# Optimization experiments

Hardware: AMD Instinct MI355X
Metric: run time of the kernel (lower is better)

## Reference

```python
"""Hybrid decoder layer (Hymba-style parallel head groups).

One trunk layer:
  h  = RMSNorm(x)
  z  = h @ W_in  (one combined projection; columns split between the two mixers)
  A  = causal sliding-window GQA (window 128) with ALiBi bias and per-head sinks
  R  = RWKV-7 time mixing (token-shift lerp, data-dependent decay, generalised delta-rule state)
  x  = x + concat([A, R]) @ W_out
  x  = x + relu(RMSNorm(x) @ W_up)^2 @ W_down
Then a final RMSNorm.

Inputs: x (BATCH, SEQ, D_MODEL) float32 plus per-layer parameters stacked on a leading DEPTH axis.
Output: (BATCH, SEQ, D_MODEL).
"""
import jax, jax.numpy as jnp
from jax import lax

D_MODEL = 1024
BATCH = 16
SEQ = 4096
DEPTH = 1

HEAD_DIM = 64
N_ATTN_HEADS = 8
N_KV_HEADS = 2
GQA_GROUP = N_ATTN_HEADS // N_KV_HEADS
ATTN_WIDTH = N_ATTN_HEADS * HEAD_DIM
KV_WIDTH = N_KV_HEADS * HEAD_DIM
N_RWKV_HEADS = 8
RWKV_WIDTH = N_RWKV_HEADS * HEAD_DIM
MIX_WIDTH = ATTN_WIDTH + RWKV_WIDTH
WINDOW = 128
BLOCK = 128
DECAY_LORA = 64
ICLR_LORA = 64
GATE_LORA = 128
RWKV_SHIFT_WIDTH = 3 * RWKV_WIDTH + DECAY_LORA + ICLR_LORA + GATE_LORA
IN_WIDTH = ATTN_WIDTH + 2 * KV_WIDTH + RWKV_SHIFT_WIDTH
D_FF = 4 * D_MODEL
RMS_EPS = 1e-6
GN_EPS = 64e-5
L2_EPS = 1e-12
NEG_INF = -1e30


def rms_norm(x, g):
    xf = x.astype(jnp.float32)
    y = xf * lax.rsqrt(jnp.mean(xf * xf, axis=-1, keepdims=True) + RMS_EPS)
    return (y * g.astype(jnp.float32)).astype(x.dtype)


def alibi_slopes():
    h = jnp.arange(1, N_ATTN_HEADS + 1, dtype=jnp.float32)
    return jnp.exp2(-8.0 * h / N_ATTN_HEADS)


def sliding_window_attention(q, k, v, sinks):
    B, T = q.shape[0], q.shape[1]
    nb = T // BLOCK
    qb = q.reshape(B, nb, BLOCK, N_KV_HEADS, GQA_GROUP, HEAD_DIM)

    def band(t):
        tp = jnp.pad(t, ((0, 0), (BLOCK, 0), (0, 0), (0, 0)))
        tp = tp.reshape(B, nb + 1, BLOCK, N_KV_HEADS, HEAD_DIM)
        return jnp.concatenate([tp[:, :-1], tp[:, 1:]], axis=2)

    kb, vb = band(k), band(v)
    s = jnp.einsum('bnqkgd,bnskd->bnkgqs', qb, kb).astype(jnp.float32) * (HEAD_DIM ** -0.5)
    qi = jnp.arange(BLOCK)[:, None]
    kj = jnp.arange(2 * BLOCK)[None, :]
    dist = qi - kj + BLOCK
    bias = -alibi_slopes().reshape(N_KV_HEADS, GQA_GROUP, 1, 1) * dist.astype(jnp.float32)
    key_pos = jnp.arange(nb)[:, None] * BLOCK + jnp.arange(2 * BLOCK)[None, :] - BLOCK
    valid = ((dist >= 0) & (dist < WINDOW))[None] & (key_pos >= 0)[:, None, :]
    s = jnp.where(valid[None, :, None, None], s + bias, NEG_INF)
    sink = sinks.astype(jnp.float32).reshape(1, 1, N_KV_HEADS, GQA_GROUP, 1, 1)
    m = jnp.maximum(jnp.max(s, axis=-1, keepdims=True), sink)
    e = jnp.exp(s - m)
    p = e / (jnp.sum(e, axis=-1, keepdims=True) + jnp.exp(sink - m))
    o = jnp.einsum('bnkgqs,bnskd->bnqkgd', p.astype(vb.dtype), vb)
    return o.reshape(B, T, ATTN_WIDTH)


def rwkv7_recurrence(r, w, k, v, a, b):
    B, _, H, N = r.shape

    def step(S, inp):
        rt, wt, kt, vt, at, bt = inp
        sa = jnp.einsum('bhij,bhj->bhi', S, at)
        S = S * wt[:, :, None, :] + sa[..., None] * bt[:, :, None, :] + vt[..., None] * kt[:, :, None, :]
        return S, jnp.einsum('bhij,bhj->bhi', S, rt)

    xs = tuple(jnp.moveaxis(t, 1, 0) for t in (r, w, k, v, a, b))
    S0 = jnp.zeros((B, H, N, N), jnp.float32)
    _, y = lax.scan(step, S0, xs)
    return jnp.moveaxis(y, 0, 1)


def rwkv7_time_mix(xr, xk, xv, xw, xa, xg, w0, w2, a0, a2, g2, k_k, k_a, r_k, ln_w, ln_b):
    out_dtype = xr.dtype
    f = lambda t: t.astype(jnp.float32)
    xr, xk, xv, xw, xa, xg = f(xr), f(xk), f(xv), f(xw), f(xa), f(xg)
    B, T, _ = xr.shape
    heads = lambda t: t.reshape(B, T, N_RWKV_HEADS, HEAD_DIM)
    w_log = -jax.nn.softplus(-(f(w0) + jnp.tanh(xw) @ f(w2))) - 0.5
    decay = jnp.exp(-jnp.exp(w_log))
    a = jax.nn.sigmoid(f(a0) + xa @ f(a2))
    g = jax.nn.sigmoid(xg) @ f(g2)
    kk = heads(xk * f(k_k))
    kk = kk / jnp.maximum(jnp.sqrt(jnp.sum(kk * kk, axis=-1, keepdims=True)), L2_EPS)
    k = xk * (1.0 + (a - 1.0) * f(k_a))
    r_h, k_h, v_h, a_h = heads(xr), heads(k), heads(xv), heads(a)
    y = rwkv7_recurrence(r_h, heads(decay), k_h, v_h, -kk, kk * a_h)
    mu = jnp.mean(y, axis=-1, keepdims=True)
    var = jnp.mean(jnp.square(y - mu), axis=-1, keepdims=True)
    y = ((y - mu) * lax.rsqrt(var + GN_EPS)).reshape(B, T, RWKV_WIDTH) * f(ln_w) + f(ln_b)
    bonus = jnp.sum(r_h * k_h * f(r_k).reshape(N_RWKV_HEADS, HEAD_DIM), axis=-1, keepdims=True) * v_h
    y = (y + bonus.reshape(B, T, RWKV_WIDTH)) * g
    return y.astype(out_dtype)


def setup_inputs(seed: int = 0) -> dict:
    key = jax.random.key(seed)
    ks = jax.random.split(key, 20)
    f32 = jnp.float32
    L = DEPTH

    def nrm(k, shape, scale):
        return jax.random.normal(k, shape, f32) * scale

    return {
        'x': nrm(ks[0], (BATCH, SEQ, D_MODEL), 1.0),
        'attn_norm_g': 1.0 + nrm(ks[1], (L, D_MODEL), 0.02),
        'w_in': nrm(ks[2], (L, D_MODEL, IN_WIDTH), D_MODEL ** -0.5),
        'attn_sinks': nrm(ks[3], (L, N_ATTN_HEADS), 1.0),
        'rwkv_mu': jax.random.uniform(ks[4], (L, RWKV_SHIFT_WIDTH), f32),
        'w0': jax.random.uniform(ks[5], (L, RWKV_WIDTH), f32, -4.0, 0.0),
        'w2': nrm(ks[6], (L, DECAY_LORA, RWKV_WIDTH), 0.5 * DECAY_LORA ** -0.5),
        'a0': nrm(ks[7], (L, RWKV_WIDTH), 0.1),
        'a2': nrm(ks[8], (L, ICLR_LORA, RWKV_WIDTH), ICLR_LORA ** -0.5),
        'g2': nrm(ks[9], (L, GATE_LORA, RWKV_WIDTH), GATE_LORA ** -0.5),
        'k_k': 0.85 + nrm(ks[10], (L, RWKV_WIDTH), 0.02),
        'k_a': 1.0 + nrm(ks[11], (L, RWKV_WIDTH), 0.02),
        'r_k': nrm(ks[12], (L, RWKV_WIDTH), 0.1),
        'ln_x_w': 1.0 + nrm(ks[13], (L, RWKV_WIDTH), 0.02),
        'ln_x_b': nrm(ks[14], (L, RWKV_WIDTH), 0.02),
        'w_out': nrm(ks[15], (L, MIX_WIDTH, D_MODEL), MIX_WIDTH ** -0.5),
        'mlp_norm_g': 1.0 + nrm(ks[16], (L, D_MODEL), 0.02),
        'w_up': nrm(ks[17], (L, D_MODEL, D_FF), D_MODEL ** -0.5),
        'w_down': nrm(ks[18], (L, D_FF, D_MODEL), D_FF ** -0.5),
        'final_norm_g': 1.0 + nrm(ks[19], (D_MODEL,), 0.02),
    }


def reference(x, attn_norm_g, w_in, attn_sinks, rwkv_mu, w0, w2, a0, a2, g2, k_k, k_a, r_k,
              ln_x_w, ln_x_b, w_out, mlp_norm_g, w_up, w_down, final_norm_g):
    B, T, _ = x.shape
    c1 = ATTN_WIDTH
    c2 = c1 + KV_WIDTH
    c3 = c2 + KV_WIDTH
    r1 = RWKV_WIDTH
    r2 = 2 * RWKV_WIDTH
    r3 = 3 * RWKV_WIDTH
    r4 = r3 + DECAY_LORA
    r5 = r4 + ICLR_LORA
    for l in range(DEPTH):
        h = rms_norm(x, attn_norm_g[l])
        z = h @ w_in[l]
        q = z[..., :c1].reshape(B, T, N_ATTN_HEADS, HEAD_DIM)
        ka = z[..., c1:c2].reshape(B, T, N_KV_HEADS, HEAD_DIM)
        va = z[..., c2:c3].reshape(B, T, N_KV_HEADS, HEAD_DIM)
        attn_out = sliding_window_attention(q, ka, va, attn_sinks[l])
        zr = z[..., c3:]
        zr_prev = jnp.pad(zr, ((0, 0), (1, 0), (0, 0)))[:, :-1]
        zs = zr + (zr_prev - zr) * rwkv_mu[l]
        rwkv_out = rwkv7_time_mix(zs[..., :r1], zs[..., r1:r2], zs[..., r2:r3],
                                  zs[..., r3:r4], zs[..., r4:r5], zs[..., r5:],
                                  w0[l], w2[l], a0[l], a2[l], g2[l], k_k[l], k_a[l], r_k[l],
                                  ln_x_w[l], ln_x_b[l])
        x = x + jnp.concatenate([attn_out, rwkv_out], axis=-1) @ w_out[l]
        h = rms_norm(x, mlp_norm_g[l])
        x = x + jnp.square(jax.nn.relu(h @ w_up[l])) @ w_down[l]
    return rms_norm(x, final_norm_g)
```

## Files before the change

### kernel.hip

```cpp
#include <hip/hip_runtime.h>
#include <hip/hip_cooperative_groups.h>
#include <cstdio>
#include <cstdint>
namespace cg = cooperative_groups;
namespace pg8 {
#define PG8_LAS __attribute__((address_space(3)))
typedef unsigned short bf16_t;
typedef short bf16x8 __attribute__((ext_vector_type(8)));
typedef float f32x4 __attribute__((ext_vector_type(4)));
typedef unsigned u32x4 __attribute__((ext_vector_type(4)));
constexpr int BM = 256, BK = 64, HALF = 128, HTB = HALF * BK * 2  , STAGE_BYTES = 8 * HTB, NXCD = 8, WGM = 8;

__host__ __device__ __forceinline__ int lds_byte(int r, int c) { const int st = (r >> 4) * 2 + (c >> 5), rr = r & 15, cc = c & 31, ob = rr * 64 + cc * 2; return st * 1024 + (ob ^ (((ob >> 9) & 1) << 5)); }
__host__ __device__ __forceinline__ void stage_rc(int b, int& R, int& C) { const int st = b / 1024, sb = b % 1024, swz = sb ^ (((sb >> 9) & 1) << 5); R = (st >> 1) * 16 + swz / 64; C = (st & 1) * 32 + (swz % 64) / 2; }
__host__ __device__ __forceinline__ int perm32(int rho) { const int n = rho >> 4, i = rho & 15; return 8 * (i >> 2) + 4 * n + (i & 3); }

struct Unit { int pm, pn; };
struct Gemm { const bf16_t* A; const bf16_t* Bt; int M, N, K; };

struct StaticOrder {
    int nM, nN, nwg, G, c;
    __host__ __device__ void init(int M, int N, int G_, int c_) { nM = M / BM; nN = N / BM; nwg = nM * nN; G = G_; c = c_; }
    __host__ __device__ bool next(int i, Unit& u) const {
        const long L = (long)i * G + c; if (L >= nwg) return false;
// ... 102 lines not shown
        if (wr == 1) PG8_BAR;
        PG8_WAIT_V(2); PG8_BAR;
        PG8_STAGE(PG8_SB(1, 0), cB + kstep, voffB); PG8_STAGE(PG8_SA(1, 0), cA + kstep, voffA); PG8_STAGE(PG8_SB(1, 1), cB + hstep + kstep, voffB);
        PG8_WAIT_V(6); PG8_BAR;
    } else {
        PG8_STAGE(PG8_SB(0, 0), cB, voffB); PG8_STAGE(PG8_SA(0, 0), cA, voffA); PG8_STAGE(PG8_SB(0, 1), cB + hstep, voffB); PG8_STAGE(PG8_SA(0, 1), cA + hstep, voffA);
        if (wr == 1) PG8_BAR;
        PG8_WAIT_V(4); PG8_BAR;
        PG8_STAGE(PG8_SB(1, 0), cB + kstep, voffB); PG8_STAGE(PG8_SA(1, 0), cA + kstep, voffA); PG8_STAGE(PG8_SB(1, 1), cB + hstep + kstep, voffB);
        PG8_WAIT_V(6); PG8_BAR;
    }
    for (;;) {
        const bool has_next = S.next(ui + 1, nxt);
        const char* nA = has_next ? (const char*)g.A + (size_t)nxt.pm * tstep : cA; const char* nB = has_next ? (const char*)g.Bt + (size_t)nxt.pn * tstep : cB;
#pragma nounroll
        for (int t = 0; t < nt; t += 2) {
            const bool last = (t == nt - 2);
            const char* a1 = cA + (size_t)(t + 1) * kstep;
            const char* a2 = last ? nA : cA + (size_t)(t + 2) * kstep; const char* b2 = last ? nB : cB + (size_t)(t + 2) * kstep;
            const char* a3 = a2 + kstep; const char* b3 = b2 + kstep;
            if (last && has_next) S.a_ready(nxt);
            if constexpr (SP2) {
            PG8_LDB(B0, 0, 0); PG8_LDB(B1, 0, 1); PG8_SCHED; PG8_LDA(At, 0, 0); PG8_STAGE(PG8_SA(1, 1), a1 + hstep, voffA);
            PG8_WAIT_V(8); PG8_WAIT_L(0); PG8_BAR; PG8_MMA(0, 0, At, B0); PG8_MMA(0, 1, At, B1); PG8_BAR; PG8_SCHED;
            PG8_LDA(At, 0, 1); PG8_STAGE(PG8_SB(0, 0), b2, voffB); PG8_STAGE(PG8_SB(0, 1), b2 + hstep, voffB); PG8_STAGE(PG8_SA(0, 0), a2, voffA);
            PG8_WAIT_V(8); PG8_WAIT_L(0); PG8_BAR; PG8_MMA(1, 0, At, B0); PG8_MMA(1, 1, At, B1); PG8_BAR; PG8_SCHED;
            PG8_LDB(B0, 1, 0); PG8_LDB(B1, 1, 1); PG8_SCHED; PG8_LDA(At, 1, 0); PG8_STAGE(PG8_SA(0, 1), a2 + hstep, voffA);
            PG8_WAIT_V(8); PG8_WAIT_L(0); PG8_BAR; PG8_MMA(0, 0, At, B0); PG8_MMA(0, 1, At, B1); PG8_BAR; PG8_SCHED;
            PG8_LDA(At, 1, 1); PG8_STAGE(PG8_SB(1, 0), b3, voffB); PG8_STAGE(PG8_SB(1, 1), b3 + hstep, voffB); PG8_STAGE(PG8_SA(1, 0), a3, voffA);
            PG8_WAIT_V(8); PG8_WAIT_L(0); PG8_BAR; PG8_MMA(1, 0, At, B0); PG8_MMA(1, 1, At, B1); PG8_BAR; PG8_SCHED;
            } else {
            PG8_LDB(B0, 0, 0); PG8_SCHED; PG8_LDA(At, 0, 0); PG8_STAGE(PG8_SA(1, 1), a1 + hstep, voffA);
            PG8_WAIT_L(8); PG8_BAR; PG8_WAIT_L(0); PG8_MMA(0, 0, At, B0); PG8_BAR; PG8_SCHED;
            PG8_LDB(B1, 0, 1); PG8_STAGE(PG8_SB(0, 0), b2, voffB);
            PG8_BAR; PG8_WAIT_L(0); PG8_MMA(0, 1, At, B1); PG8_BAR;
            PG8_LDA(At, 0, 1); PG8_STAGE(PG8_SA(0, 0), a2, voffA);
            PG8_BAR; PG8_WAIT_L(0); PG8_MMA(1, 0, At, B0); PG8_BAR; PG8_SCHED;
            PG8_STAGE(PG8_SB(0, 1), b2 + hstep, voffB);
            PG8_WAIT_V(6); PG8_BAR; PG8_MMA(1, 1, At, B1); PG8_BAR;
            PG8_LDB(B0, 1, 0); PG8_SCHED; PG8_LDA(At, 1, 0); PG8_STAGE(PG8_SA(0, 1), a2 + hstep, voffA);
            PG8_WAIT_L(8); PG8_BAR; PG8_WAIT_L(0); PG8_MMA(0, 0, At, B0); PG8_BAR; PG8_SCHED;
            PG8_LDB(B1, 1, 1); PG8_STAGE(PG8_SB(1, 0), b3, voffB);
            PG8_BAR; PG8_WAIT_L(0); PG8_MMA(0, 1, At, B1); PG8_BAR;
            PG8_LDA(At, 1, 1); PG8_STAGE(PG8_SA(1, 0), a3, voffA);
            PG8_BAR; PG8_WAIT_L(0); PG8_MMA(1, 0, At, B0); PG8_BAR; PG8_SCHED;
            PG8_STAGE(PG8_SB(1, 1), b3 + hstep, voffB);
            PG8_WAIT_V(6); PG8_BAR; PG8_MMA(1, 1, At, B1); PG8_BAR;
            }
        }
        if constexpr (ALIGN_EPI) { if (wr == 0) PG8_BAR; }
        if constexpr (!Epi::AFTER_DRAIN) { E(acc, cur, wr, wc, fr, fq); S.done(cur); }
        if (!has_next) break;
#pragma unroll
        for (int a = 0; a < 2; ++a)
#pragma unroll
            for (int b = 0; b < 2; ++b)
#pragma unroll
                for (int m = 0; m < 4; ++m)
#pragma unroll
                    for (int n = 0; n < 2; ++n) acc[a][b][m][n] = (f32x4){0.f, 0.f, 0.f, 0.f};
        cur = nxt; cA = nA; cB = nB; ++ui;
        if constexpr (ALIGN_EPI) { if (wr == 1) PG8_BAR; }
    }
    PG8_WAIT_V(0);
    if constexpr (!ALIGN_EPI) { if (wr == 0) PG8_BAR; }
    PG8_BAR;
    if constexpr (Epi::AFTER_DRAIN) { E.fused(acc, cur, wr, wc, fr, fq, lds, wid, lane); S.done(cur); }
#undef PG8_SA
#undef PG8_SB
#undef PG8_STAGE
#undef PG8_LDA
#undef PG8_LDB
#undef PG8_MMA
#undef PG8_WAIT_V
#undef PG8_WAIT_L
#undef PG8_BAR
#undef PG8_SCHED
}
}
#ifndef REP_SCAN
#define REP_SCAN 1
#endif
#ifndef REP_ATTN
#define REP_ATTN 1
#endif
#ifndef REP_HELP
#define REP_HELP 1
#endif
#ifndef REP_P4
#define REP_P4 1
#endif
#ifndef REP_P1
#define REP_P1 1
#endif
#ifndef REP_P2
#define REP_P2 1
#endif
#ifndef REP_CHAIN
#define REP_CHAIN 1
#endif
#ifndef PG8_SP2
#define PG8_SP2 true
#endif
#ifndef PG8_ALIGN
#define PG8_ALIGN true
#endif
constexpr int NWAVES = 8;
constexpr int BATCH = 16, T = 4096, D = 1024, M = BATCH * T;
constexpr int INW = 2560, FF = 4096, NLORA = 1536, KLORA = 256;
constexpr int ZR0 = 768;
constexpr float RMS_EPS = 1e-6f, GN_EPS = 64e-5f;
constexpr size_t MiB = 1u << 20;
constexpr size_t WS_WIN = 2 * MiB, WS_WOUT = 8 * MiB, WS_WUP = 10 * MiB, WS_WDOWN = 18 * MiB, WS_BL = 26 * MiB;
constexpr size_t WS_MIX = 32 * MiB, WS_XN = 160 * MiB, WS_Z = 288 * MiB, WS_ALORA = 608 * MiB, WS_LORA = 640 * MiB, WS_H = 288 * MiB, WS_PB = 832 * MiB, WS_QB = 896 * MiB, WS_END = 960 * MiB;
constexpr int LDS_BYTES = 147456;

#define GAS __attribute__((address_space(1)))
#define LAS __attribute__((address_space(3)))
typedef unsigned short bf16;
typedef unsigned v4u __attribute__((ext_vector_type(4)));
typedef unsigned v2u __attribute__((ext_vector_type(2)));
typedef float f32x4 __attribute__((ext_vector_type(4)));
typedef float f32x2 __attribute__((ext_vector_type(2)));
typedef float f32x16 __attribute__((ext_vector_type(16)));
typedef short bf16x8 __attribute__((ext_vector_type(8)));
typedef short s16x4 __attribute__((ext_vector_type(4)));
#define LDS_WAIT() asm volatile("s_waitcnt lgkmcnt(0)" ::: "memory")
#define VM_WAIT() asm volatile("s_waitcnt vmcnt(0)" ::: "memory")
typedef __bf16 bf16x2_t __attribute__((ext_vector_type(2)));
__device__ __forceinline__ unsigned f2bf(float f) { return (unsigned)__builtin_bit_cast(unsigned short, (__bf16)f); }
__device__ __forceinline__ unsigned pk2(float lo, float hi) { const bf16x2_t v = __builtin_convertvector((f32x2){lo, hi}, bf16x2_t); return __builtin_bit_cast(unsigned, v); }
__device__ __forceinline__ float bf2f(unsigned short b) { return __builtin_bit_cast(float, (unsigned)b << 16); }
__device__ __forceinline__ float bflo(unsigned w) { return __builtin_bit_cast(float, w << 16); }
__device__ __forceinline__ float bfhi(unsigned w) { return __builtin_bit_cast(float, w & 0xffff0000u); }
__device__ __forceinline__ float wave_sum(float v) {
#pragma unroll
    for (int o = 1; o < 64; o <<= 1) v += __shfl_xor(v, o);
    return v;
}
template <int CTRL, int RM = 0xF> __device__ __forceinline__ float dppf(float v) { return __builtin_bit_cast(float, __builtin_amdgcn_update_dpp(0, __builtin_bit_cast(int, v), CTRL, RM, 0xF, true)); }
__device__ __forceinline__ float red16(float v) { v += dppf<0xB1>(v); v += dppf<0x4E>(v); v += dppf<0x141>(v); v += dppf<0x140>(v); return v; }
__device__ __forceinline__ float red4(float v) { v += dppf<0xB1>(v); v += dppf<0x4E>(v); return v; }
__device__ __forceinline__ float red8(float v) { v += dppf<0xB1>(v); v += dppf<0x4E>(v); v += dppf<0x141>(v); return v; }
__device__ __forceinline__ float wsum(float v) {
    v += dppf<0xB1>(v); v += dppf<0x4E>(v); v += dppf<0x141>(v); v += dppf<0x140>(v);
    v += dppf<0x142, 0xA>(v); v += dppf<0x143, 0xC>(v);
    return __builtin_bit_cast(float, __builtin_amdgcn_readlane(__builtin_bit_cast(int, v), 63));
}
__device__ __forceinline__ float sigmoidf_(float x) { return __builtin_amdgcn_rcpf(1.0f + __expf(-x)); }
#define WG_BAR_LDS() do { asm volatile("s_waitcnt lgkmcnt(0)" ::: "memory"); __builtin_amdgcn_s_barrier(); asm volatile("" ::: "memory"); } while (0)
__device__ __forceinline__ void wg_global_sync() { VM_WAIT(); __syncthreads(); __builtin_amdgcn_fence(__ATOMIC_ACQUIRE, "agent"); VM_WAIT(); }

struct Args { const float* in[20]; float* out; unsigned char* ws; };
__device__ __forceinline__ void team_barrier(unsigned* cnt, unsigned np) {
    VM_WAIT(); __syncthreads();
    if (threadIdx.x == 0) {
        __builtin_amdgcn_fence(__ATOMIC_RELEASE, "agent"); VM_WAIT();
        __hip_atomic_fetch_add(cnt, 1u, __ATOMIC_RELAXED, __HIP_MEMORY_SCOPE_AGENT);
        unsigned sp = 0;
        while (__hip_atomic_load(cnt, __ATOMIC_RELAXED, __HIP_MEMORY_SCOPE_AGENT) < np) { __builtin_amdgcn_s_sleep(2); if (++sp > (1u << 22)) break; }
        __builtin_amdgcn_fence(__ATOMIC_ACQUIRE, "agent"); VM_WAIT();
    }
    __syncthreads();
}
__device__ __forceinline__ void p0_transpose_item(const float* W, int K, int N, bf16* WT, LAS float* scr, int item, int lane) {
    const int nblk = N / 32, kb = item / nblk, nb = item % nblk, k0 = 64 * kb, n0 = 32 * nb;
#pragma unroll 8
    for (int i = 0; i < 32; ++i) { const int kk = 2 * i + (lane >> 5); scr[kk * 33 + (lane & 31)] = W[(size_t)(k0 + kk) * N + n0 + (lane & 31)]; }
    LDS_WAIT(); asm volatile("" ::: "memory");
    const int c = lane & 7;
#pragma unroll
    for (int j = 0; j < 4; ++j) { const int n = (lane >> 3) + 8 * j; const LAS float* s = scr + (8 * c) * 33 + n;
        v4u o; o.x = pk2(s[0 * 33], s[1 * 33]); o.y = pk2(s[2 * 33], s[3 * 33]); o.z = pk2(s[4 * 33], s[5 * 33]); o.w = pk2(s[6 * 33], s[7 * 33]);
        *(GAS v4u*)(WT + (size_t)(n0 + n) * K + k0 + 8 * c) = o; }
    LDS_WAIT(); asm volatile("" ::: "memory");
}
template <int NR> __device__ __forceinline__ void rms_rows_to_bf16(const float* x0, size_t xstride, const float* g, bf16* o0, size_t ostride, int lane) {
    const GAS f32x4* gr = (const GAS f32x4*)g + lane;
    f32x4 v[NR][4]; float s[NR];
#pragma unroll
    for (int r = 0; r < NR; ++r) { const GAS f32x4* xr = (const GAS f32x4*)(x0 + r * xstride) + lane;
#pragma unroll
        for (int j = 0; j < 4; ++j) v[r][j] = xr[64 * j]; }
#pragma unroll
    for (int r = 0; r < NR; ++r) { float a = 0.f;
#pragma unroll
        for (int j = 0; j < 4; ++j) a += (v[r][j].x * v[r][j].x + v[r][j].y * v[r][j].y) + (v[r][j].z * v[r][j].z + v[r][j].w * v[r][j].w);
        s[r] = a; }
#pragma unroll
    for (int r = 0; r < NR; ++r) { const float rstd = __builtin_amdgcn_rsqf(wsum(s[r]) * (1.f / D) + RMS_EPS);
        GAS unsigned long long* o8 = (GAS unsigned long long*)(o0 + r * ostride) + lane;
#pragma unroll
        for (int j = 0; j < 4; ++j) { const f32x4 gg = gr[64 * j]; o8[64 * j] = (unsigned long long)pk2(v[r][j].x * rstd * gg.x, v[r][j].y * rstd * gg.y) | ((unsigned long long)pk2(v[r][j].z * rstd * gg.z, v[r][j].w * rstd * gg.w) << 32); } }
}
template <int NR> __device__ __forceinline__ void rms_rows_inplace(float* x0, size_t xstride, const float* g, int lane) {
    const GAS f32x4* gr = (const GAS f32x4*)g + lane;
    f32x4 v[NR][4]; float s[NR];
#pragma unroll
    for (int r = 0; r < NR; ++r) { const GAS f32x4* xr = (const GAS f32x4*)(x0 + r * xstride) + lane;
#pragma unroll
        for (int j = 0; j < 4; ++j) v[r][j] = xr[64 * j]; }
#pragma unroll
    for (int r = 0; r < NR; ++r) { float a = 0.f;
#pragma unroll
        for (int j = 0; j < 4; ++j) a += (v[r][j].x * v[r][j].x + v[r][j].y * v[r][j].y) + (v[r][j].z * v[r][j].z + v[r][j].w * v[r][j].w);
        s[r] = a; }
#pragma unroll
    for (int r = 0; r < NR; ++r) { const float rstd = __builtin_amdgcn_rsqf(wsum(s[r]) * (1.f / D) + RMS_EPS);
        GAS f32x4* xr = (GAS f32x4*)(x0 + r * xstride) + lane;
#pragma unroll
        for (int j = 0; j < 4; ++j) { const f32x4 gg = gr[64 * j]; xr[64 * j] = v[r][j] * rstd * gg; } }
}

__device__ __forceinline__ void lora_in_row(const bf16* Z, const float* mu, bf16* AL, int m, int lane) {
    const int c = 4 * lane;
    const v2u zc = *(const GAS v2u*)(Z + (size_t)m * INW + 2304 + c);
    const bool hasp = (m % T) != 0;
    const v2u zp = *(const GAS v2u*)(Z + (size_t)(hasp ? m - 1 : m) * INW + 2304 + c);
    const float fac = hasp ? 1.f : 0.f;
    const f32x4 mv = *(const GAS f32x4*)(mu + 1536 + c);
    float z[4] = {bflo(zc.x), bfhi(zc.x), bflo(zc.y), bfhi(zc.y)}, p[4] = {bflo(zp.x) * fac, bfhi(zp.x) * fac, bflo(zp.y) * fac, bfhi(zp.y) * fac}, o[4];
#pragma unroll
    for (int j = 0; j < 4; ++j) { const float v = z[j] + (p[j] - z[j]) * mv[j];
        o[j] = (c < 64) ? (1.f - 2.f / (1.f + __expf(2.f * v))) : ((c < 128) ? v : sigmoidf_(v)); }
    v2u w; w.x = pk2(o[0], o[1]); w.y = pk2(o[2], o[3]);
    *(GAS v2u*)(AL + (size_t)m * KLORA + c) = w;
}

constexpr int AT_KSTR = 144, AT_VSTR = 520, AT_VOFF = 256 * AT_KSTR;
__device__ __forceinline__ int crow(int r, int hi) { return (r & 3) + 8 * (r >> 2) + 4 * hi; }
__device__ __forceinline__ void attn_unit(LAS unsigned char* lds, const bf16* Z, bf16* MIX, const float* sinks, int b, int nb, int kvh) {
    const int tid = threadIdx.x, wid = __builtin_amdgcn_readfirstlane(tid >> 6), lane = tid & 63;
    __syncthreads();
#pragma unroll
    for (int i = 0; i < 4; ++i) {
        const int chunk = tid + 512 * i, key = chunk >> 3, c8 = chunk & 7, kpos = nb * 128 - 128 + key;
        v4u kv = (v4u){0u, 0u, 0u, 0u}, vv = (v4u){0u, 0u, 0u, 0u};
        if (kpos >= 0) { const bf16* zr = Z + (size_t)(b * T + kpos) * INW + 512 + kvh * 64 + c8 * 8; kv = *(const GAS v4u*)zr; vv = *(const GAS v4u*)(zr + 128); }
        *(LAS v4u*)(lds + key * AT_KSTR + c8 * 16) = kv;
        LAS unsigned short* vt = (LAS unsigned short*)(lds + AT_VOFF + (c8 * 8) * AT_VSTR + key * 2);
#pragma unroll
        for (int e = 0; e < 4; ++e) { vt[(2 * e) * (AT_VSTR / 2)] = (unsigned short)(vv[e] & 0xffffu); vt[(2 * e + 1) * (AT_VSTR / 2)] = (unsigned short)(vv[e] >> 16); }
    }
    __syncthreads();
    const int g = wid >> 1, hq = kvh * 4 + g, qhalf = wid & 1, q = lane & 31, hh = lane >> 5;
    const float slope = exp2f(-(float)(hq + 1)), sink = sinks[hq];
    for (int qt = 0; qt < 2; ++qt) {
        const int q0 = qhalf * 64 + qt * 32, qi = q0 + q, kt0 = q0 >> 5; const size_t m = (size_t)b * T + nb * 128 + qi;
        bf16x8 qf[4];
#pragma unroll
        for (int s = 0; s < 4; ++s) qf[s] = *(const GAS bf16x8*)(Z + m * INW + hq * 64 + 16 * s + 8 * hh);
        f32x16 sc[5];
#pragma unroll
        for (int i = 0; i < 5; ++i) {
#pragma unroll
            for (int r = 0; r < 16; ++r) sc[i][r] = 0.f;
#pragma unroll
            for (int s = 0; s < 4; ++s) { const bf16x8 a = *(const LAS bf16x8*)(lds + (32 * (kt0 + i) + q) * AT_KSTR + (16 * s + 8 * hh) * 2); sc[i] = __builtin_amdgcn_mfma_f32_32x32x16_bf16(a, qf[s], sc[i], 0, 0, 0); }
        }
        float mx = -1e30f;
#pragma unroll
        for (int i = 0; i < 5; ++i)
#pragma unroll
            for (int r = 0; r < 16; ++r) { const int kj = 32 * (kt0 + i) + crow(r, hh), dist = qi - kj + 128; const bool valid = (dist >= 0) && (dist < 128) && (nb * 128 - 128 + kj >= 0);
                const float v = valid ? (sc[i][r] * 0.125f - slope * (float)dist) : -1e30f; sc[i][r] = v; mx = fmaxf(mx, v); }
        mx = fmaxf(mx, __shfl_xor(mx, 32)); mx = fmaxf(mx, sink);
        float sum = 0.f;
#pragma unroll
        for (int i = 0; i < 5; ++i)
#pragma unroll
            for (int r = 0; r < 16; ++r) { const float e = __expf(sc[i][r] - mx); sc[i][r] = e; sum += e; }
        sum += __shfl_xor(sum, 32);
        const float inv = 1.0f / (sum + __expf(sink - mx));
        f32x16 o[2];
#pragma unroll
        for (int r = 0; r < 16; ++r) { o[0][r] = 0.f; o[1][r] = 0.f; }
#pragma unroll
        for (int i = 0; i < 5; ++i)
#pragma unroll
            for (int s = 0; s < 2; ++s) {
                v4u pw;
#pragma unroll
                for (int j = 0; j < 4; ++j) pw[j] = pk2(sc[i][8 * s + 2 * j] * inv, sc[i][8 * s + 2 * j + 1] * inv);
                const bf16x8 xs = __builtin_bit_cast(bf16x8, pw);
                const int kb = 32 * (kt0 + i) + 16 * s + 4 * hh;
#pragma unroll
                for (int dt = 0; dt < 2; ++dt) { const LAS unsigned char* vp = lds + AT_VOFF + (dt * 32 + q) * AT_VSTR + kb * 2;
                    const s16x4 lo = *(const LAS s16x4*)vp, hi = *(const LAS s16x4*)(vp + 16);
                    const bf16x8 pa = __builtin_shufflevector(lo, hi, 0, 1, 2, 3, 4, 5, 6, 7);
                    o[dt] = __builtin_amdgcn_mfma_f32_32x32x16_bf16(pa, xs, o[dt], 0, 0, 0); }
            }
        bf16* orow = MIX + m * D + hq * 64 + 4 * hh;
#pragma unroll
        for (int dt = 0; dt < 2; ++dt)
#pragma unroll
            for (int r4 = 0; r4 < 4; ++r4) { v2u w; w.x = pk2(o[dt][4 * r4], o[dt][4 * r4 + 1]); w.y = pk2(o[dt][4 * r4 + 2], o[dt][4 * r4 + 3]); *(GAS v2u*)(orow + dt * 32 + 8 * r4) = w; }
    }
}

constexpr int TC = 16, NCH = T / TC;
constexpr int SC_W = 0, SC_A = TC * 64, SC_B = 2 * TC * 64, SC_K = 3 * TC * 64, SC_R = 4 * TC * 64, SC_V = 5 * TC * 64, SC_G = 6 * TC * 64, SC_BON = 7 * TC * 64, SC_YP = 7 * TC * 64 + 64, SC_BUF = SC_YP + TC * 32 * 4;
static_assert(2 * SC_BUF * 4 <= 131072, "scan LDS");
struct ScanConst { f32x4 mu_r, mu_k, mu_v, w0, a0, kk, ka, rk; };
struct ScanRaw { v2u zr[3], zp[3], lo[3]; float fac; };
__device__ __forceinline__ f32x4 unpack4(v2u p) { return (f32x4){bflo(p.x), bfhi(p.x), bflo(p.y), bfhi(p.y)}; }
__device__ __forceinline__ float sum4(f32x4 v) { return (v.x + v.y) + (v.z + v.w); }
__device__ __forceinline__ void scan_load(ScanRaw& R, const bf16* Z, const bf16* LORA, int b, int h, int t0, int k4, int lane) {
    const int t = 4 * k4 + (lane >> 4), hc = h * 64 + 4 * (lane & 15); const size_t m = (size_t)b * T + t0 + t; const bool hasp = (t0 + t) > 0; R.fac = hasp ? 1.f : 0.f;
    const bf16* zrow = Z + m * INW + ZR0 + hc; const bf16* prow = hasp ? zrow - INW : zrow; const bf16* lrow = LORA + m * NLORA + hc;
#pragma unroll
    for (int j = 0; j < 3; ++j) { R.zr[j] = *(const GAS v2u*)(zrow + 512 * j); R.zp[j] = *(const GAS v2u*)(prow + 512 * j); R.lo[j] = *(const GAS v2u*)(lrow + 512 * j); }
}
__device__ __forceinline__ void scan_store(LAS float* buf, const ScanRaw& R, int k4, int lane, const ScanConst& c) {
    const int t = 4 * k4 + (lane >> 4), cg = lane & 15;
    const f32x4 zr = unpack4(R.zr[0]), zk = unpack4(R.zr[1]), zv = unpack4(R.zr[2]);
    const f32x4 xr = zr + (unpack4(R.zp[0]) * R.fac - zr) * c.mu_r, xk = zk + (unpack4(R.zp[1]) * R.fac - zk) * c.mu_k, xv = zv + (unpack4(R.zp[2]) * R.fac - zv) * c.mu_v;
    const f32x4 lw = unpack4(R.lo[0]) + c.w0, la = unpack4(R.lo[1]) + c.a0, g = unpack4(R.lo[2]);
    f32x4 w, a;
#pragma unroll
    for (int e = 0; e < 4; ++e) { w[e] = __expf(-0.60653066f * sigmoidf_(lw[e])); a[e] = sigmoidf_(la[e]); }
    const f32x4 kkr = xk * c.kk; const float ss = red16(sum4(kkr * kkr)); const f32x4 kk = kkr * __builtin_amdgcn_rsqf(fmaxf(ss, 1e-24f));
    const f32x4 k = xk * (1.f + (a - 1.f) * c.ka);
    const float bon = red16(sum4(xr * k * c.rk));
    *(LAS f32x4*)(buf + SC_W + t * 64 + 4 * cg) = w; *(LAS f32x4*)(buf + SC_A + t * 64 + 4 * cg) = -kk; *(LAS f32x4*)(buf + SC_B + t * 64 + 4 * cg) = kk * a; *(LAS f32x4*)(buf + SC_K + t * 64 + 4 * cg) = k;
    *(LAS f32x4*)(buf + SC_R + t * 64 + 4 * cg) = xr; *(LAS f32x4*)(buf + SC_V + t * 64 + 4 * cg) = xv; *(LAS f32x4*)(buf + SC_G + t * 64 + 4 * cg) = g; if (cg == 0) buf[SC_BON + t] = bon;
}
__device__ __forceinline__ void scan_output(const LAS float* buf, float* Y, bf16* PB, bf16* QB, int b, int h, int half, int t0, int k4, int lane, f32x2 lnw2, f32x2 lnb2) {
    const int t = 4 * k4 + (lane >> 4), cg = lane & 15, row = half * 32 + 2 * cg; const size_t m = (size_t)b * T + t0 + t;
    const LAS f32x4* yp = (const LAS f32x4*)(buf + SC_YP + (t * 32 + 2 * cg) * 4);
    f32x2 y; y.x = sum4(yp[0]); y.y = sum4(yp[1]);
    const f32x2 v = *(const LAS f32x2*)(buf + SC_V + t * 64 + row), g = *(const LAS f32x2*)(buf + SC_G + t * 64 + row);
    const float bon = buf[SC_BON + t];
    const f32x2 P = g * lnw2, Q = (lnb2 + v * bon) * g;
    const size_t off = m * 512 + h * 64 + row;
    *(GAS f32x2*)(Y + off) = y; *(GAS unsigned*)(PB + off) = pk2(P.x, P.y); *(GAS unsigned*)(QB + off) = pk2(Q.x, Q.y);
}
struct ScanOps { f32x4 a, w, b, k, r; float v0, v1; };
__device__ __forceinline__ void scan_ops_load(ScanOps& o, const LAS float* buf, int t, int slice, int vrow) {
    o.a = *(const LAS f32x4*)(buf + SC_A + t * 64 + slice * 4); o.w = *(const LAS f32x4*)(buf + SC_W + t * 64 + slice * 4); o.b = *(const LAS f32x4*)(buf + SC_B + t * 64 + slice * 4);
    o.k = *(const LAS f32x4*)(buf + SC_K + t * 64 + slice * 4); o.r = *(const LAS f32x4*)(buf + SC_R + t * 64 + slice * 4);
    o.v0 = buf[SC_V + t * 64 + vrow]; o.v1 = buf[SC_V + t * 64 + vrow + 16];
}
__device__ __forceinline__ void scan_steps(LAS float* buf, f32x2 (&S0)[2], f32x2 (&S1)[2], int slice, int rq, int vrow) {
    ScanOps cur; scan_ops_load(cur, buf, 0, slice, vrow);
    float yp0 = 0.f, yp1 = 0.f;
#pragma unroll
    for (int t = 0; t < TC; ++t) {
        ScanOps nxt; if (t + 1 < TC) scan_ops_load(nxt, buf, t + 1, slice, vrow);
        __builtin_amdgcn_sched_barrier(0);
        const f32x2 a[2] = {cur.a.xy, cur.a.zw}, w[2] = {cur.w.xy, cur.w.zw}, bb[2] = {cur.b.xy, cur.b.zw}, k[2] = {cur.k.xy, cur.k.zw}, r[2] = {cur.r.xy, cur.r.zw};
        const f32x2 d0 = S0[0] * a[0] + S0[1] * a[1], d1 = S1[0] * a[0] + S1[1] * a[1];
        float e0 = d0.x + d0.y, e1 = d1.x + d1.y;
        e0 += dppf<0xB1>(e0); e1 += dppf<0xB1>(e1); yp0 += dppf<0xB1>(yp0); yp1 += dppf<0xB1>(yp1);
        e0 += dppf<0x4E>(e0); e1 += dppf<0x4E>(e1); yp0 += dppf<0x4E>(yp0); yp1 += dppf<0x4E>(yp1);
        e0 += dppf<0x141>(e0); e1 += dppf<0x141>(e1);
        if (t > 0) { buf[SC_YP + ((t - 1) * 32 + rq) * 4 + (slice >> 2)] = yp0; buf[SC_YP + ((t - 1) * 32 + rq + 16) * 4 + (slice >> 2)] = yp1; }
        e0 += dppf<0x140>(e0); e1 += dppf<0x140>(e1);
        const f32x2 sa0v = {e0, e0}, sa1v = {e1, e1}, v0v = {cur.v0, cur.v0}, v1v = {cur.v1, cur.v1};
#pragma unroll
        for (int q = 0; q < 2; ++q) { S0[q] = S0[q] * w[q] + (sa0v * bb[q] + v0v * k[q]); S1[q] = S1[q] * w[q] + (sa1v * bb[q] + v1v * k[q]); }
        const f32x2 y0 = S0[0] * r[0] + S0[1] * r[1], y1 = S1[0] * r[0] + S1[1] * r[1];
        yp0 = y0.x + y0.y; yp1 = y1.x + y1.y;
        __builtin_amdgcn_sched_barrier(0);
        if (t + 1 < TC) cur = nxt;
    }
    yp0 = red4(yp0); yp1 = red4(yp1);
    buf[SC_YP + ((TC - 1) * 32 + rq) * 4 + (slice >> 2)] = yp0; buf[SC_YP + ((TC - 1) * 32 + rq + 16) * 4 + (slice >> 2)] = yp1;
}
__device__ __forceinline__ void scan_unit(LAS float* lds, const bf16* Z, const bf16* LORA, float* Y, bf16* PB, bf16* QB, const Args& args, int b, int h, int half) {
    const int tid = threadIdx.x, wid = __builtin_amdgcn_readfirstlane(tid >> 6), lane = tid & 63;
    __syncthreads();
    if (wid < 4) {
        const int slice = tid & 15, rq = tid >> 4, vrow = half * 32 + rq;
        f32x2 S0[2], S1[2];
#pragma unroll
        for (int q = 0; q < 2; ++q) { S0[q] = (f32x2){0.f, 0.f}; S1[q] = (f32x2){0.f, 0.f}; }
        WG_BAR_LDS();
        for (int ch = 0; ch < NCH; ++ch) { scan_steps(lds + (ch & 1) * SC_BUF, S0, S1, slice, rq, vrow); WG_BAR_LDS(); }
    } else {
        const int k4 = wid - 4, hc4 = h * 64 + 4 * (lane & 15), row = h * 64 + half * 32 + 2 * (lane & 15);
        ScanConst c; c.mu_r = *(const GAS f32x4*)(args.in[4] + hc4); c.mu_k = *(const GAS f32x4*)(args.in[4] + 512 + hc4); c.mu_v = *(const GAS f32x4*)(args.in[4] + 1024 + hc4); c.w0 = *(const GAS f32x4*)(args.in[5] + hc4); c.a0 = *(const GAS f32x4*)(args.in[7] + hc4);
        c.kk = *(const GAS f32x4*)(args.in[10] + hc4); c.ka = *(const GAS f32x4*)(args.in[11] + hc4); c.rk = *(const GAS f32x4*)(args.in[12] + hc4);
        const f32x2 lnw2 = *(const GAS f32x2*)(args.in[13] + row), lnb2 = *(const GAS f32x2*)(args.in[14] + row);
        ScanRaw Re, Ro; scan_load(Re, Z, LORA, b, h, 0, k4, lane); scan_store(lds, Re, k4, lane, c); scan_load(Ro, Z, LORA, b, h, TC, k4, lane); scan_load(Re, Z, LORA, b, h, 2 * TC, k4, lane);
        WG_BAR_LDS();
        for (int ch = 0; ch < NCH; ch += 2) {
            {
                LAS float* oth = lds + SC_BUF;
                if (ch > 0) scan_output(oth, Y, PB, QB, b, h, half, (ch - 1) * TC, k4, lane, lnw2, lnb2);
                scan_store(oth, Ro, k4, lane, c);
                if (ch + 3 < NCH) scan_load(Ro, Z, LORA, b, h, (ch + 3) * TC, k4, lane);
                WG_BAR_LDS();
            }
            {
                LAS float* oth = lds;
                scan_output(oth, Y, PB, QB, b, h, half, ch * TC, k4, lane, lnw2, lnb2);
                if (ch + 2 < NCH) { scan_store(oth, Re, k4, lane, c); if (ch + 4 < NCH) scan_load(Re, Z, LORA, b, h, (ch + 4) * TC, k4, lane); }
                WG_BAR_LDS();
            }
        }
        scan_output(lds + ((NCH - 1) & 1) * SC_BUF, Y, PB, QB, b, h, half, (NCH - 1) * TC, k4, lane, lnw2, lnb2);
    }
    __syncthreads();
}
__device__ __forceinline__ void rwkv_post_panel(const float* Y, const bf16* PB, const bf16* QB, bf16* MIX, int pm, int wave, int lane) {
    const int tsub = lane >> 4, cg = lane & 15;
    for (int j0 = 0; j0 < 64; j0 += 4) {
        f32x4 y[4]; v2u p[4], q[4];
#pragma unroll
        for (int u = 0; u < 4; ++u) { const size_t off = (size_t)(pm * 256 + (j0 + u) * 4 + tsub) * 512 + wave * 64 + 4 * cg; y[u] = *(const GAS f32x4*)(Y + off); p[u] = *(const GAS v2u*)(PB + off); q[u] = *(const GAS v2u*)(QB + off); }
#pragma unroll
        for (int u = 0; u < 4; ++u) { const size_t m = (size_t)(pm * 256 + (j0 + u) * 4 + tsub);
            const float mean = red16(sum4(y[u])) * (1.f / 64.f); const f32x4 d = y[u] - mean; const float var = red16(sum4(d * d)) * (1.f / 64.f);
            const f32x4 o = d * __builtin_amdgcn_rsqf(var + GN_EPS) * unpack4(p[u]) + unpack4(q[u]);
            v2u pw; pw.x = pk2(o[0], o[1]); pw.y = pk2(o[2], o[3]);
            *(GAS v2u*)(MIX + m * D + 512 + wave * 64 + 4 * cg) = pw; }
    }
}

__global__ void __launch_bounds__(NWAVES * 64, 2) mk_fwd(Args args) {
    extern __shared__ __attribute__((aligned(16))) unsigned char lds_raw[];
    LAS unsigned char* lds = (LAS unsigned char*)lds_raw;
    cg::grid_group grid = cg::this_grid();
    const int tid = threadIdx.x, lane = tid & 63, wave = __builtin_amdgcn_readfirstlane(tid >> 6);
    const int G = gridDim.x, bx = blockIdx.x;
    unsigned char* ws = args.ws;
    const float* x = args.in[0]; float* out = args.out;
    bf16* WIN = (bf16*)(ws + WS_WIN); bf16* WOUT = (bf16*)(ws + WS_WOUT); bf16* WUP = (bf16*)(ws + WS_WUP); bf16* WDOWN = (bf16*)(ws + WS_WDOWN); bf16* BL = (bf16*)(ws + WS_BL);
    bf16* MIX = (bf16*)(ws + WS_MIX); float* Yb = (float*)(ws + WS_XN); bf16* PB = (bf16*)(ws + WS_PB); bf16* QB = (bf16*)(ws + WS_QB); bf16* XN = (bf16*)(ws + WS_XN); bf16* Zb = (bf16*)(ws + WS_Z); bf16* AL = (bf16*)(ws + WS_ALORA); bf16* LORA = (bf16*)(ws + WS_LORA); bf16* HB = (bf16*)(ws + WS_H);

    {
        LAS float* scr = (LAS float*)(lds + wave * 16384);
        const int gw = bx * NWAVES + wave, NGW = G * NWAVES;
        constexpr int I_IN = (D / 64) * (INW / 32), I_OUT = (D / 64) * (D / 32), I_UP = (D / 64) * (FF / 32), I_DN = (FF / 64) * (D / 32);
        constexpr int NITEMS = I_IN + I_OUT + I_UP + I_DN;
        for (int it = gw; it < NITEMS; it += NGW) {
            int r = it;
            if (r < I_IN) { p0_transpose_item(args.in[2], D, INW, WIN, scr, r, lane); continue; } r -= I_IN;
            if (r < I_OUT) { p0_transpose_item(args.in[15], D, D, WOUT, scr, r, lane); continue; } r -= I_OUT;
            if (r < I_UP) { p0_transpose_item(args.in[17], D, FF, WUP, scr, r, lane); continue; } r -= I_UP;
            p0_transpose_item(args.in[18], FF, D, WDOWN, scr, r, lane);
        }
        if (bx == 0) for (int i = tid; i < 16384; i += NWAVES * 64) ((unsigned*)ws)[i] = 0u;
        for (int idx = bx * (NWAVES * 64) + tid; idx < NLORA * KLORA; idx += G * NWAVES * 64) {
            const int n = idx / KLORA, k = idx % KLORA; float v = 0.f;
            if (n < 512) { if (k < 64) v = args.in[6][k * 512 + n]; }
            else if (n < 1024) { if (k >= 64 && k < 128) v = args.in[8][(k - 64) * 512 + (n - 512)]; }
            else { if (k >= 128) v = args.in[9][(k - 128) * 512 + (n - 1024)]; }
            BL[idx] = (bf16)f2bf(v);
        }
        for (int m = gw * 4; m < M; m += NGW * 4) rms_rows_to_bf16<4>(x + (size_t)m * D, D, args.in[1], XN + (size_t)m * D, D, lane);
    }
    grid.sync();
    for (int rep_ = 0; rep_ < REP_P1; ++rep_) {
        pg8::Gemm g{XN, WIN, M, INW, D}; pg8::StaticOrder S; S.init(M, INW, G, bx);
        pg8::EpiBf16<0> E{Zb, INW, nullptr, 0, 0, 1.f};
#ifndef NO_P1
        pg8::gemm_phase<pg8::EpiBf16<0>, pg8::StaticOrder, PG8_ALIGN, PG8_SP2>(lds, g, S, E);
#endif
    }
    grid.sync();
    if (bx < M / 256) { const int pm = bx;
        for (int r = wave * 4; r < 256; r += NWAVES * 4) {
#pragma unroll
            for (int q = 0; q < 4; ++q) lora_in_row(Zb, args.in[4], AL, pm * 256 + r + q, lane); }
        wg_global_sync();
        pg8::Gemm g{AL, BL, M, NLORA, KLORA}; pg8::PanelOrder S{pm, NLORA / 256};
        pg8::EpiBf16<0> E{LORA, NLORA, nullptr, 0, 0, 1.f};
#ifndef NO_P1B
        pg8::gemm_phase<pg8::EpiBf16<0>, pg8::PanelOrder, PG8_ALIGN, PG8_SP2>(lds, g, S, E);
#endif
    }
    grid.sync();
    {
        for (int u = bx; u < BATCH * 32 * 2; u += G) attn_unit(lds, Zb, MIX, args.in[3], u >> 6, (u >> 1) & 31, u & 1);
        for (int u = bx; u < BATCH * 16; u += G) scan_unit((LAS float*)lds, Zb, LORA, Yb, PB, QB, args, u >> 4, (u >> 1) & 7, u & 1);
    }
    grid.sync();
    for (int rep_ = 0; rep_ < REP_CHAIN; ++rep_) if (bx < M / 256) { const int pm = bx;
        rwkv_post_panel(Yb, PB, QB, MIX, pm, wave, lane);
        wg_global_sync();
        { pg8::Gemm g{MIX, WOUT, M, D, D}; pg8::PanelOrder S{pm, D / 256}; pg8::EpiResF32 E{x, out, D};

#ifndef NO_P35
          pg8::gemm_phase<pg8::EpiResF32, pg8::PanelOrder, PG8_ALIGN, PG8_SP2>(lds, g, S, E);
#endif
 }
        wg_global_sync();
        for (int r = wave * 4; r < 256; r += NWAVES * 4) rms_rows_to_bf16<4>(out + (size_t)(pm * 256 + r) * D, D, args.in[16], XN + (size_t)(pm * 256 + r) * D, D, lane);
        wg_global_sync();
        for (int r4_ = 0; r4_ < REP_P4; ++r4_)
        { pg8::Gemm g{XN, WUP, M, FF, D}; pg8::PanelOrder S{pm, FF / 256}; pg8::EpiBf16<2> E{HB, FF, nullptr, 0, 0, 1.f};

#ifndef NO_P4
          pg8::gemm_phase<pg8::EpiBf16<2>, pg8::PanelOrder, PG8_ALIGN, PG8_SP2>(lds, g, S, E);
#endif
 }
        wg_global_sync();
        { const int xq = bx & 7, role = (bx >> 3) & 3, q = bx >> 5; unsigned* tcnt = (unsigned*)ws + (size_t)(q * 8 + xq) * 128;
          team_barrier(tcnt, 4u);
          pg8::Gemm g{HB, WDOWN, M, D, FF}; pg8::TeamOrder S{q * 32 + xq, 8, role, 4, 1}; pg8::EpiResF32 E{out, out, D};
          pg8::gemm_phase<pg8::EpiResF32, pg8::TeamOrder, PG8_ALIGN, PG8_SP2>(lds, g, S, E);
          team_barrier(tcnt + 64, 4u); }
        for (int r = wave * 4; r < 256; r += NWAVES * 4) rms_rows_inplace<4>(out + (size_t)(pm * 256 + r) * D, D, args.in[19], lane);
    }
}

extern "C" void kernel_launch(void* const* d_in, const int* in_sizes, int n_in, void* d_out, int out_size, void* d_ws, size_t ws_size, hipStream_t stream) {
    static int grid = 0;
    if (grid == 0) {
        if (n_in != 20 || in_sizes[0] != M * D || out_size != M * D || ws_size < WS_END) { fprintf(stderr, "kernel_launch: unexpected shapes (n_in %d, in0 %d, out %d, ws %zu)\n", n_in, n_in > 0 ? in_sizes[0] : -1, out_size, ws_size); grid = -1; return; }
        int dev = 0, cus = 0, per_cu = 0;
        if (hipGetDevice(&dev) != hipSuccess || hipDeviceGetAttribute(&cus, hipDeviceAttributeMultiprocessorCount, dev) != hipSuccess) { grid = -1; return; }
        if (hipFuncSetAttribute((const void*)mk_fwd, hipFuncAttributeMaxDynamicSharedMemorySize, LDS_BYTES) != hipSuccess) { fprintf(stderr, "kernel_launch: hipFuncSetAttribute failed\n"); grid = -1; return; }
        if (hipOccupancyMaxActiveBlocksPerMultiprocessor(&per_cu, (const void*)mk_fwd, NWAVES * 64, LDS_BYTES) != hipSuccess || per_cu < 1) { fprintf(stderr, "kernel_launch: occupancy query says %d\n", per_cu); (void)hipGetLastError(); per_cu = 1; }
        if (cus < M / 256) { fprintf(stderr, "kernel_launch: needs >= 256 CUs\n"); grid = -1; return; }
        grid = M / 256;
    }
    if (grid < 0) return;
    Args a{};
    for (int i = 0; i < 20; ++i) a.in[i] = (const float*)d_in[i];
    a.out = (float*)d_out; a.ws = (unsigned char*)d_ws;
    void* kargs[] = {&a};
    hipError_t e = hipLaunchCooperativeKernel((const void*)mk_fwd, dim3(grid), dim3(NWAVES * 64), kargs, LDS_BYTES, stream);
    if (e != hipSuccess) fprintf(stderr, "kernel_launch: cooperative launch failed: %s (grid %d)\n", hipGetErrorString(e), grid);
}
```

Before: 2.680 ms.

## Replace cooperative grid syncs with hierarchical per-XCD atomic barrier

Swaps three cooperative-groups grid.sync calls for a custom two-level barrier. Workgroups first arrive on a per-XCD counter, then one leader per XCD arrives on a top-level counter, and release is signalled through generation words. The goal is less contention and latency than a flat grid-wide barrier across chiplets. It adds timeout escape paths, LDS state for cached counts, and the risk of ordering bugs if the XCC_ID read or the fences are wrong.

```diff
diff --git a/kernel.hip b/kernel.hip
--- a/kernel.hip
+++ b/kernel.hip
@@ -278,6 +278,75 @@
 __device__ __forceinline__ void wg_global_sync() { VM_WAIT(); __syncthreads(); __builtin_amdgcn_fence(__ATOMIC_ACQUIRE, "agent"); VM_WAIT(); }
 
 struct Args { const float* in[20]; float* out; unsigned char* ws; };
+#define RLX_AGENT __ATOMIC_RELAXED, __HIP_MEMORY_SCOPE_AGENT
+#define XB_TMO      128
+#define XB_XCNT(j)  (256  + 64 * (j))
+#define XB_XSUB(j)  (1280 + 64 * (j))
+#define XB_XGEN(j)  (2304 + 64 * (j))
+#define XB_TOP      3328
+#define XB_TOPGEN   3392
+#define XCD_BAR_WORDS 3456
+#define XB_SPIN_CAP (1u << 18)
+
+__device__ __forceinline__ unsigned xb_ld(unsigned* p)              { return __hip_atomic_load(p, __ATOMIC_RELAXED, __HIP_MEMORY_SCOPE_AGENT); }
+__device__ __forceinline__ unsigned xb_add(unsigned* p, unsigned v) { return __hip_atomic_fetch_add(p, v, __ATOMIC_RELAXED, __HIP_MEMORY_SCOPE_AGENT); }
+__device__ __forceinline__ unsigned xb_xcc_id() { return (unsigned)__builtin_amdgcn_s_getreg((3 << 11) | 20) & 0xFu; }
+#define XB_SPIN(cond, bar) do { unsigned _sp = 0; while (cond) { __builtin_amdgcn_s_sleep(1); \
+    if ((++_sp & 255u) == 0u) { if (xb_ld(&(bar)[XB_TMO])) break; if (_sp > XB_SPIN_CAP) { atomicAdd(&(bar)[XB_TMO], 1u); break; } } } } while (0)
+
+struct XcdBarrier {
+    unsigned* bar; unsigned x;
+    volatile LAS unsigned* st;
+};
+
+__device__ __forceinline__ XcdBarrier xcd_barrier_post(unsigned* bar, volatile LAS unsigned* st) {
+    XcdBarrier b; b.bar = bar; b.x = xb_xcc_id(); b.st = st;
+    if (threadIdx.x == 0) (void)xb_add(&bar[XB_XCNT(b.x)], 1u);
+    return b;
+}
+__device__ __forceinline__ void xcd_barrier_complete(unsigned* bar, unsigned x, unsigned& nloc, unsigned& nx) {
+    const unsigned G = gridDim.x * gridDim.y * gridDim.z;
+    unsigned sum, cnt, mine, sp = 0u;
+    for (;;) {
+        sum = 0u; cnt = 0u; mine = 0u;
+#pragma unroll
+        for (unsigned j = 0; j < 16; ++j) { const unsigned c = xb_ld(&bar[XB_XCNT(j)]); sum += c; cnt += (c > 0u) ? 1u : 0u; mine = (j == x) ? c : mine; }
+        if (sum == G) break;
+        __builtin_amdgcn_s_sleep(1);
+        if ((++sp & 255u) == 0u) { if (xb_ld(&bar[XB_TMO])) break; if (sp > XB_SPIN_CAP) { atomicAdd(&bar[XB_TMO], 1u); break; } }
+    }
+    nloc = mine > 0u ? mine : 1u; nx = cnt > 0u ? cnt : 1u;
+}
+
+__device__ __forceinline__ void xcd_barrier(const XcdBarrier& b) {
+    asm volatile("s_waitcnt vmcnt(0)" ::: "memory");
+    __syncthreads();
+    if (threadIdx.x == 0) {
+        unsigned* bar = b.bar;
+        __builtin_amdgcn_s_waitcnt(0);
+        unsigned nloc = b.st[0], nx = b.st[1];
+        if (nloc == 0u) { xcd_barrier_complete(bar, b.x, nloc, nx); b.st[0] = nloc; b.st[1] = nx; }
+        const unsigned old = xb_add(&bar[XB_XSUB(b.x)], 1u);
+        const unsigned gen = old / nloc;
+        if (old + 1u == (gen + 1u) * nloc) {
+            __builtin_amdgcn_fence(__ATOMIC_RELEASE, "agent");
+            asm volatile("s_waitcnt vmcnt(0)" ::: "memory");
+            const unsigned og = xb_add(&bar[XB_TOP], 1u);
+            const unsigned tg = og / nx;
+            if (og + 1u == (tg + 1u) * nx) xb_add(&bar[XB_TOPGEN], 1u);
+            else XB_SPIN(xb_ld(&bar[XB_TOPGEN]) == tg, bar);
+            __builtin_amdgcn_fence(__ATOMIC_ACQUIRE, "agent");
+            xb_add(&bar[XB_XGEN(b.x)], 1u);
+            asm volatile("s_waitcnt vmcnt(0)" ::: "memory");
+        } else {
+            XB_SPIN(xb_ld(&bar[XB_XGEN(b.x)]) == gen, bar);
+            __builtin_amdgcn_fence(__ATOMIC_ACQUIRE, "agent");
+            asm volatile("s_waitcnt vmcnt(0)" ::: "memory");
+        }
+    }
+    __syncthreads();
+}
+
 __device__ __forceinline__ void team_barrier(unsigned* cnt, unsigned np) {
     VM_WAIT(); __syncthreads();
     if (threadIdx.x == 0) {
@@ -548,6 +617,9 @@
     extern __shared__ __attribute__((aligned(16))) unsigned char lds_raw[];
     LAS unsigned char* lds = (LAS unsigned char*)lds_raw;
     cg::grid_group grid = cg::this_grid();
+    volatile LAS unsigned* bar_st = (volatile LAS unsigned*)(lds + 131072 + 64);
+    if (threadIdx.x == 0) { bar_st[0] = 0u; bar_st[1] = 0u; }
+    __syncthreads();
     const int tid = threadIdx.x, lane = tid & 63, wave = __builtin_amdgcn_readfirstlane(tid >> 6);
     const int G = gridDim.x, bx = blockIdx.x;
     unsigned char* ws = args.ws;
@@ -578,6 +650,7 @@
         for (int m = gw * 4; m < M; m += NGW * 4) rms_rows_to_bf16<4>(x + (size_t)m * D, D, args.in[1], XN + (size_t)m * D, D, lane);
     }
     grid.sync();
+    const XcdBarrier xbar = xcd_barrier_post((unsigned*)ws + 8192, bar_st);
     for (int rep_ = 0; rep_ < REP_P1; ++rep_) {
         pg8::Gemm g{XN, WIN, M, INW, D}; pg8::StaticOrder S; S.init(M, INW, G, bx);
         pg8::EpiBf16<0> E{Zb, INW, nullptr, 0, 0, 1.f};
@@ -585,7 +658,7 @@
         pg8::gemm_phase<pg8::EpiBf16<0>, pg8::StaticOrder, PG8_ALIGN, PG8_SP2>(lds, g, S, E);
 #endif
     }
-    grid.sync();
+    xcd_barrier(xbar);
     if (bx < M / 256) { const int pm = bx;
         for (int r = wave * 4; r < 256; r += NWAVES * 4) {
 #pragma unroll
@@ -597,12 +670,12 @@
         pg8::gemm_phase<pg8::EpiBf16<0>, pg8::PanelOrder, PG8_ALIGN, PG8_SP2>(lds, g, S, E);
 #endif
     }
-    grid.sync();
+    xcd_barrier(xbar);
     {
         for (int u = bx; u < BATCH * 32 * 2; u += G) attn_unit(lds, Zb, MIX, args.in[3], u >> 6, (u >> 1) & 31, u & 1);
         for (int u = bx; u < BATCH * 16; u += G) scan_unit((LAS float*)lds, Zb, LORA, Yb, PB, QB, args, u >> 4, (u >> 1) & 7, u & 1);
     }
-    grid.sync();
+    xcd_barrier(xbar);
     for (int rep_ = 0; rep_ < REP_CHAIN; ++rep_) if (bx < M / 256) { const int pm = bx;
         rwkv_post_panel(Yb, PB, QB, MIX, pm, wave, lane);
         wg_global_sync();
```

Measured after the change: 2.642 ms. No clear change (-1.4%).
